# Performance work log

Hardware: AMD Instinct MI355X
Metric: run time of the kernel (lower is better)

The kernel has to match this reference:

```python
import functools
import jax, jax.numpy as jnp
from jax import lax

D_MODEL = 1024
BATCH = 2
SEQ = 8192
DEPTH = 2
DEC_BATCH = 128
DEC_SEQ = 4
PAST_LEN = 16384

HEAD_DIM = 64
MIX_WIDTH = D_MODEL
MEM_HEADS = 4
MEM_WIDTH = MEM_HEADS * HEAD_DIM
MAIN_WIDTH = MIX_WIDTH - MEM_WIDTH
RWKV_HEADS = MAIN_WIDTH // HEAD_DIM
DECAY_LORA = 64
AAA_LORA = 64
GATE_LORA = 128
RWKV_COLS = 3 * MAIN_WIDTH + DECAY_LORA + AAA_LORA + GATE_LORA
A_IN_COLS = RWKV_COLS + MEM_WIDTH
SWA_Q_HEADS = MAIN_WIDTH // HEAD_DIM
SWA_KV_HEADS = 4
SWA_GROUP = SWA_Q_HEADS // SWA_KV_HEADS
KV_WIDTH = SWA_KV_HEADS * HEAD_DIM
WINDOW = 128
BLOCK = 128
N_MEM = 256
D_FF = 4 * D_MODEL
N_A = DEPTH // 2
N_B = DEPTH - N_A
ROPE_THETA = 10000.0
NORM_EPS = 1e-6
LNX_EPS = 6.4e-4
L2_EPS = 1e-12
ATTN_SCALE = HEAD_DIM ** -0.5


def rms_norm(x, g):
    xf = x.astype(jnp.float32)
    y = xf * lax.rsqrt(jnp.mean(xf * xf, axis=-1, keepdims=True) + NORM_EPS)
    return (y * g.astype(jnp.float32)).astype(x.dtype)


def rope(x, pos):
    half = HEAD_DIM // 2
    freqs = jnp.power(ROPE_THETA, -jnp.arange(half, dtype=jnp.float32) / half)
    ang = pos.astype(jnp.float32)[:, None] * freqs[None, :]
    cos, sin = jnp.cos(ang)[:, None, :], jnp.sin(ang)[:, None, :]
    xf = x.astype(jnp.float32)
    x1, x2 = xf[..., :half], xf[..., half:]
    return jnp.concatenate([x1 * cos - x2 * sin, x2 * cos + x1 * sin], axis=-1).astype(x.dtype)


def wkv_scan(r, w, k, v, a, b, S0):
    def step(S, inp):
        r_t, w_t, k_t, v_t, a_t, b_t = inp
        sa = jnp.einsum('bhij,bhj->bhi', S, a_t)
        S = S * w_t[:, :, None, :] + sa[..., None] * b_t[:, :, None, :] + v_t[..., None] * k_t[:, :, None, :]
        return S, jnp.einsum('bhij,bhj->bhi', S, r_t)
    xs = tuple(jnp.moveaxis(t, 1, 0) for t in (r, w, k, v, a, b))
    S, ys = lax.scan(step, S0, xs)
    return jnp.moveaxis(ys, 0, 1), S


def rwkv_time_mix(p, shift_prev, wkv_prev, mu, w_w2, w0, w_a2, a0, w_g2, k_k, k_a, r_k, lnx_w, lnx_b):
    B, T, _ = p.shape
    f32 = jnp.float32
    pf = p.astype(f32)
    prev = jnp.concatenate([shift_prev.astype(f32)[:, None], pf[:, :-1]], axis=1)
    ps = pf + (prev - pf) * mu.astype(f32)
    i1, i2, i3 = MAIN_WIDTH, 2 * MAIN_WIDTH, 3 * MAIN_WIDTH
    i4, i5 = i3 + DECAY_LORA, i3 + DECAY_LORA + AAA_LORA
    r, k, v, wd, ad, gd = jnp.split(ps, [i1, i2, i3, i4, i5], axis=-1)
    w_log = -jax.nn.softplus(-(w0.astype(f32) + jnp.tanh(wd) @ w_w2.astype(f32))) - 0.5
    decay = jnp.exp(-jnp.exp(w_log))
    a = jax.nn.sigmoid(a0.astype(f32) + ad @ w_a2.astype(f32))
    g = jax.nn.sigmoid(gd) @ w_g2.astype(f32)
    hs = lambda t: t.reshape(B, T, RWKV_HEADS, HEAD_DIM)
    kk = hs(k * k_k.astype(f32))
    kk = kk / jnp.maximum(jnp.linalg.norm(kk, axis=-1, keepdims=True), L2_EPS)
    k = k * (1.0 + (a - 1.0) * k_a.astype(f32))
    r_h, k_h, v_h, a_h = hs(r), hs(k), hs(v), hs(a)
    y, wkv = wkv_scan(r_h, hs(decay), k_h, v_h, -kk, kk * a_h, wkv_prev.astype(f32))
    mean = jnp.mean(y, axis=-1, keepdims=True)
    var = jnp.mean(jnp.square(y - mean), axis=-1, keepdims=True)
    y = ((y - mean) * lax.rsqrt(var + LNX_EPS)).reshape(B, T, MAIN_WIDTH) * lnx_w.astype(f32) + lnx_b.astype(f32)
    bonus = jnp.sum(r_h * k_h * r_k.astype(f32), axis=-1, keepdims=True) * v_h
    out = (y + bonus.reshape(B, T, MAIN_WIDTH)) * g
    return out.astype(p.dtype), p[:, -1], wkv.astype(wkv_prev.dtype)


def memory_kv(mem, g_norm, w_kv, g_knorm):
    B, M, _ = mem.shape
    kv = rms_norm(mem, g_norm) @ w_kv
    k = rms_norm(kv[..., :MEM_WIDTH].reshape(B, M, MEM_HEADS, HEAD_DIM), g_knorm)
    v = kv[..., MEM_WIDTH:].reshape(B, M, MEM_HEADS, HEAD_DIM)
    return k, v


def memory_attention(q, g_qnorm, mem_k, mem_v):
    B, T, _ = q.shape
    qh = rms_norm(q.reshape(B, T, MEM_HEADS, HEAD_DIM), g_qnorm)
    s = jnp.einsum('bthd,bmhd->bhtm', qh, mem_k, preferred_element_type=jnp.float32) * ATTN_SCALE
    p = jax.nn.softmax(s, axis=-1).astype(mem_v.dtype)
    return jnp.einsum('bhtm,bmhd->bthd', p, mem_v).reshape(B, T, MEM_WIDTH)


def sink_attention(q, k, v, mask, sinks):
    s = jnp.einsum('...qhgd,...khd->...hgqk', q, k, preferred_element_type=jnp.float32) * ATTN_SCALE
    s = jnp.where(mask[..., None, None, :, :], s, -jnp.inf)
    sink = sinks.astype(jnp.float32).reshape(SWA_KV_HEADS, SWA_GROUP, 1, 1)
    m = jnp.maximum(jnp.max(s, axis=-1, keepdims=True), sink)
    p = jnp.exp(s - m)
    p = p / (jnp.sum(p, axis=-1, keepdims=True) + jnp.exp(sink - m))
    return jnp.einsum('...hgqk,...khd->...qhgd', p.astype(v.dtype), v)


def swa_prompt_context(k, v):
    B, T = k.shape[:2]
    nb = T // BLOCK
    def band(t):
        tr = jnp.concatenate([jnp.zeros_like(t[:, :BLOCK]), t], axis=1)
        tr = tr.reshape(B, nb + 1, BLOCK, SWA_KV_HEADS, HEAD_DIM)
        return jnp.concatenate([tr[:, :-1], tr[:, 1:]], axis=2)
    kb, vb = band(k), band(v)
    blk = jnp.arange(nb)[:, None] * BLOCK
    qpos = blk + jnp.arange(BLOCK)[None, :]
    kpos = blk - BLOCK + jnp.arange(2 * BLOCK)[None, :]
    rel = qpos[:, :, None] - kpos[:, None, :]
    mask = (rel >= 0) & (rel < WINDOW) & (kpos[:, None, :] >= 0)
    def attend(q, sinks):
        qb = q.reshape(B, nb, BLOCK, SWA_KV_HEADS, SWA_GROUP, HEAD_DIM)
        return sink_attention(qb, kb, vb, mask, sinks).reshape(B, T, MAIN_WIDTH)
    win = min(WINDOW, T)
    return attend, k[:, T - win:], v[:, T - win:]


def swa_sample_context(k, v, k_buf, v_buf):
    B, T = k.shape[:2]
    W = k_buf.shape[1]
    kc = jnp.concatenate([k_buf.astype(k.dtype), k], axis=1)
    vc = jnp.concatenate([v_buf.astype(v.dtype), v], axis=1)
    qpos = PAST_LEN + jnp.arange(T)
    kpos = PAST_LEN - W + jnp.arange(W + T)
    rel = qpos[:, None] - kpos[None, :]
    mask = (rel >= 0) & (rel < WINDOW)
    def attend(q, sinks):
        qh = q.reshape(B, T, SWA_KV_HEADS, SWA_GROUP, HEAD_DIM)
        return sink_attention(qh, kc, vc, mask, sinks).reshape(B, T, MAIN_WIDTH)
    return attend, kc[:, T:], vc[:, T:]


def trunk(x, pos, mem_k, mem_v, shift0, wkv0, make_swa, *, norm_mix, norm_mlp, w_out, w_up, w_down,
          mem_qnorm, w_in_a, shift_mu, w_w2, w0, w_a2, a0, w_g2, k_k, k_a, r_k, lnx_w, lnx_b,
          w_in_b, swa_qnorm, sinks, kv_norm, w_kv, swa_knorm):
    B, T, _ = x.shape
    h = x
    new_shift, new_wkv = [], []
    attend = k_state = v_state = None
    for l in range(DEPTH):
        hn = rms_norm(h, norm_mix[l])
        if l < N_A:
            proj = hn @ w_in_a[l]
            main, sh, st = rwkv_time_mix(proj[..., :RWKV_COLS], shift0[l], wkv0[l], shift_mu[l], w_w2[l],
                                         w0[l], w_a2[l], a0[l], w_g2[l], k_k[l], k_a[l], r_k[l],
                                         lnx_w[l], lnx_b[l])
            new_shift.append(sh)
            new_wkv.append(st)
            q_mem = proj[..., RWKV_COLS:]
        else:
            j = l - N_A
            proj = hn @ w_in_b[j]
            q = rms_norm(proj[..., :MAIN_WIDTH].reshape(B, T, SWA_Q_HEADS, HEAD_DIM), swa_qnorm[j])
            main = attend(rope(q, pos), sinks[j])
            q_mem = proj[..., MAIN_WIDTH:]
        mem_o = memory_attention(q_mem, mem_qnorm[l], mem_k[l], mem_v[l])
        h = h + jnp.concatenate([main, mem_o], axis=-1) @ w_out[l]
        hn = rms_norm(h, norm_mlp[l])
        h = h + jnp.square(jax.nn.relu(hn @ w_up[l])) @ w_down[l]
        if l == N_A - 1:
            kv = rms_norm(h, kv_norm) @ w_kv
            k_sh = rope(rms_norm(kv[..., :KV_WIDTH].reshape(B, T, SWA_KV_HEADS, HEAD_DIM), swa_knorm), pos)
            v_sh = kv[..., KV_WIDTH:].reshape(B, T, SWA_KV_HEADS, HEAD_DIM)
            attend, k_state, v_state = make_swa(k_sh, v_sh)
    return h, jnp.stack(new_shift), jnp.stack(new_wkv), k_state, v_state


def setup_inputs(seed: int = 0) -> dict:
    key = jax.random.key(seed)
    ks = iter(jax.random.split(key, 48))
    def nrm(shape, scale=1.0):
        return jax.random.normal(next(ks), shape, jnp.float32) * scale
    def gain(shape):
        return 1.0 + nrm(shape, 0.05)
    def unif(shape, lo, hi):
        return jax.random.uniform(next(ks), shape, jnp.float32, lo, hi)
    win = min(WINDOW, PAST_LEN)
    return {
        "x_prompt": nrm((BATCH, SEQ, D_MODEL)),
        "x_sample": nrm((DEC_BATCH, DEC_SEQ, D_MODEL)),
        "state_rwkv_shift": nrm((N_A, DEC_BATCH, RWKV_COLS)),
        "state_rwkv_wkv": nrm((N_A, DEC_BATCH, RWKV_HEADS, HEAD_DIM, HEAD_DIM), 0.5),
        "cache_swa_k": nrm((DEC_BATCH, win, SWA_KV_HEADS, HEAD_DIM)),
        "cache_swa_v": nrm((DEC_BATCH, win, SWA_KV_HEADS, HEAD_DIM)),
        "cache_mem_k": nrm((DEPTH, DEC_BATCH, N_MEM, MEM_HEADS, HEAD_DIM)),
        "cache_mem_v": nrm((DEPTH, DEC_BATCH, N_MEM, MEM_HEADS, HEAD_DIM)),
        "mem_prompt": nrm((BATCH, N_MEM, D_MODEL)),
        "norm_mix": gain((DEPTH, D_MODEL)),
        "norm_mlp": gain((DEPTH, D_MODEL)),
        "w_out": nrm((DEPTH, MIX_WIDTH, D_MODEL), MIX_WIDTH ** -0.5),
        "w_up": nrm((DEPTH, D_MODEL, D_FF), D_MODEL ** -0.5),
        "w_down": nrm((DEPTH, D_FF, D_MODEL), D_FF ** -0.5),
        "mem_norm": gain((DEPTH, D_MODEL)),
        "w_mem_kv": nrm((DEPTH, D_MODEL, 2 * MEM_WIDTH), D_MODEL ** -0.5),
        "mem_qnorm": gain((DEPTH, HEAD_DIM)),
        "mem_knorm": gain((DEPTH, HEAD_DIM)),
        "w_in_a": nrm((N_A, D_MODEL, A_IN_COLS), D_MODEL ** -0.5),
        "shift_mu": unif((N_A, RWKV_COLS), 0.0, 1.0),
        "w_w2": nrm((N_A, DECAY_LORA, MAIN_WIDTH), 0.1),
        "w0": unif((N_A, MAIN_WIDTH), -6.5, -1.5),
        "w_a2": nrm((N_A, AAA_LORA, MAIN_WIDTH), AAA_LORA ** -0.5),
        "a0": nrm((N_A, MAIN_WIDTH), 0.1),
        "w_g2": nrm((N_A, GATE_LORA, MAIN_WIDTH), GATE_LORA ** -0.5),
        "k_k": 0.85 + nrm((N_A, MAIN_WIDTH), 0.05),
        "k_a": gain((N_A, MAIN_WIDTH)),
        "r_k": nrm((N_A, RWKV_HEADS, HEAD_DIM), 0.1),
        "lnx_w": gain((N_A, MAIN_WIDTH)),
        "lnx_b": nrm((N_A, MAIN_WIDTH), 0.02),
        "w_in_b": nrm((N_B, D_MODEL, MIX_WIDTH), D_MODEL ** -0.5),
        "swa_qnorm": gain((N_B, HEAD_DIM)),
        "sinks": nrm((N_B, SWA_Q_HEADS)),
# ... rest of the reference not shown
```

## Files before the change

kernel.hip:

```cpp
#include <hip/hip_runtime.h>
#include <cstdio>
#include <cstdint>
namespace pg8 {
#define PG8_LAS __attribute__((address_space(3)))
typedef unsigned short bf16_t;
typedef short bf16x8 __attribute__((ext_vector_type(8)));
typedef float f32x4 __attribute__((ext_vector_type(4)));
typedef unsigned u32x4 __attribute__((ext_vector_type(4)));
constexpr int BM = 256, BK = 64, HALF = 128, HTB = HALF * BK * 2  , STAGE_BYTES = 8 * HTB, NXCD = 8, WGM = 8;

__host__ __device__ __forceinline__ int lds_byte(int r, int c) { const int st = (r >> 4) * 2 + (c >> 5), rr = r & 15, cc = c & 31, ob = rr * 64 + cc * 2; return st * 1024 + (ob ^ (((ob >> 9) & 1) << 5)); }
__host__ __device__ __forceinline__ void stage_rc(int b, int& R, int& C) { const int st = b / 1024, sb = b % 1024, swz = sb ^ (((sb >> 9) & 1) << 5); R = (st >> 1) * 16 + swz / 64; C = (st & 1) * 32 + (swz % 64) / 2; }
__host__ __device__ __forceinline__ int perm32(int rho) { const int n = rho >> 4, i = rho & 15; return 8 * (i >> 2) + 4 * n + (i & 3); }

struct Unit { int pm, pn; };
struct Gemm { const bf16_t* A; const bf16_t* Bt; int M, N, K; };

struct StaticOrder {
    int nM, nN, nwg, G, c;
    __host__ __device__ void init(int M, int N, int G_, int c_) { nM = M / BM; nN = N / BM; nwg = nM * nN; G = G_; c = c_; }
    __host__ __device__ bool next(int i, Unit& u) const {
        const long L = (long)i * G + c; if (L >= nwg) return false;
        int wgid = (int)L; { const int q = nwg / NXCD, r = nwg % NXCD, xcd = wgid % NXCD, off = wgid / NXCD; wgid = (xcd < r ? xcd * (q + 1) : r * (q + 1) + (xcd - r) * q) + off; }
        const int nig = WGM * nN, gid = wgid / nig, fm = gid * WGM, gsz = (nM - fm) < WGM ? (nM - fm) : WGM;
        u.pm = fm + ((wgid % nig) % gsz); u.pn = (wgid % nig) / gsz; return true;
    }
    __device__ __forceinline__ void a_ready(const Unit&) const {}
    __device__ __forceinline__ void done(const Unit&) const {}
};


typedef float f32x2_t __attribute__((ext_vector_type(2))); typedef __bf16 bf16x2_t __attribute__((ext_vector_type(2)));
__device__ __forceinline__ unsigned cvt_pk_bf16(float lo, float hi) { f32x2_t v = {lo, hi}; bf16x2_t b = __builtin_convertvector(v, bf16x2_t); return __builtin_bit_cast(unsigned, b); }
__device__ __forceinline__ u32x4 pack8(f32x4 v0, f32x4 v1) { u32x4 w; w.x = cvt_pk_bf16(v0[0], v0[1]); w.y = cvt_pk_bf16(v0[2], v0[3]); w.z = cvt_pk_bf16(v1[0], v1[1]); w.w = cvt_pk_bf16(v1[2], v1[3]); return w; }

template <int M> __device__ __forceinline__ float swz_xor(float v) { return __int_as_float(__builtin_amdgcn_ds_swizzle(__float_as_int(v), (M << 10) | 0x1f)); }
__device__ __forceinline__ float add_x32(float v) { auto r = __builtin_amdgcn_permlane32_swap(__float_as_uint(v), __float_as_uint(v), false, false); return __uint_as_float(r[0]) + __uint_as_float(r[1]); }
__device__ __forceinline__ float max_x32(float v) { auto r = __builtin_amdgcn_permlane32_swap(__float_as_uint(v), __float_as_uint(v), false, false); return fmaxf(__uint_as_float(r[0]), __uint_as_float(r[1])); }
__device__ __forceinline__ float add_x16(float v) { return v + swz_xor<16>(v); }
__device__ __forceinline__ float hsum4(f32x4 a) { return (a[0] + a[1]) + (a[2] + a[3]); }
// ... 11 lines not shown
        const int row0 = u.pm * BM + wr * 64 + fr, col0 = u.pn * BM + wc * 32 + 8 * fq;
#pragma unroll
        for (int ai = 0; ai < 2; ++ai)
#pragma unroll
            for (int m = 0; m < 4; ++m) { const int row = row0 + ai * HALF + m * 16; const float rs = row_rstd(ssq, row); bf16_t* rowp = O + (size_t)row * ldc + col0;
#pragma unroll
                for (int bj = 0; bj < 2; ++bj) { f32x4 v0 = acc[ai][bj][m][0] * rs, v1 = acc[ai][bj][m][1] * rs;
                    if (ACT == 1) {
#pragma unroll
                        for (int e = 0; e < 4; ++e) { const float a = fmaxf(v0[e], 0.f), b = fmaxf(v1[e], 0.f); v0[e] = a * a; v1[e] = b * b; } }
                    *(u32x4*)(rowp + bj * HALF) = pack8(v0, v1); } }
    }
};
struct EpiResid {
    static constexpr bool PERM = true, AFTER_DRAIN = false;
    const float* base; const float* base2; int split; float* out; bf16_t* hb; float* ssq_out;
    __device__ __forceinline__ void operator()(const f32x4 (&acc)[2][2][4][2], const Unit& u, int wr, int wc, int fr_, int fq_) const {
        int fr = fr_, fq = fq_; asm volatile("" : "+v"(fr), "+v"(fq));
        const int row0 = u.pm * BM + wr * 64 + fr, col0 = u.pn * BM + wc * 32 + 8 * fq;
#pragma unroll
        for (int ai = 0; ai < 2; ++ai)
#pragma unroll
            for (int m = 0; m < 4; ++m) { const int row = row0 + ai * HALF + m * 16;
                const float* bp = (row < split ? base + (size_t)row * 1024 : base2 + (size_t)(row - split) * 1024) + col0;
                float* op = out + (size_t)row * 1024 + col0; float ss = 0.f;
#pragma unroll
                for (int bj = 0; bj < 2; ++bj) { const f32x4 b0 = *(const f32x4*)(bp + bj * HALF), b1 = *(const f32x4*)(bp + bj * HALF + 4);
                    const f32x4 h0 = b0 + acc[ai][bj][m][0], h1 = b1 + acc[ai][bj][m][1];
                    *(f32x4*)(op + bj * HALF) = h0; *(f32x4*)(op + bj * HALF + 4) = h1;
                    if (hb) *(u32x4*)(hb + (size_t)row * 1024 + col0 + bj * HALF) = pack8(h0, h1);
                    ss += hsum4(h0 * h0) + hsum4(h1 * h1); }
                if (ssq_out) { ss = add_x16(ss); ss = add_x32(ss); if (fq == 0) ssq_out[(size_t)row * 16 + u.pn * 4 + wc] = ss; }
                if (m & 1) asm volatile("" ::: "memory"); }
    }
};
template <class Epi, class Sched, bool ALIGN_EPI = false, bool SP2 = false>
__device__ __forceinline__ void gemm_phase(PG8_LAS unsigned char* lds, const Gemm g, const Sched& S, const Epi& E, int wid_in, int lane_in) {
    const int wid = wid_in, lane = lane_in, tid = wid * 64 + lane, wr = wid >> 2, wc = wid & 3, fr = lane & 15, fq = lane >> 4;
    const int K = g.K, nt = K / BK;
    unsigned voffA[2], voffB[2];
#pragma unroll
    for (int i = 0; i < 2; ++i) { int R, C; stage_rc(tid * 16 + i * 8192, R, C); const int Rb = Epi::PERM ? ((R & ~31) + perm32(R & 31)) : R;
        voffA[i] = (unsigned)(R * K + C) * 2u; voffB[i] = (unsigned)(Rb * K + C) * 2u; }
    const size_t kstep = (size_t)(BK * 2);
    const size_t hstep = (size_t)HALF * K * 2;
    const size_t tstep = 2 * hstep;
    const unsigned ldsw = (unsigned)wid * 1024u;
    const int aoff = lds_byte(wr * 64 + fr, fq * 8), boff = lds_byte(wc * 32 + fr, fq * 8);
#define PG8_SA(b, h) (((b) * 2 + (h)) * HTB)
#define PG8_SB(b, h) ((4 + (b) * 2 + (h)) * HTB)
#define PG8_STAGE(bufoff, gbase, voff) do { _Pragma("unroll") for (int _i = 0; _i < 2; ++_i) \
        __builtin_amdgcn_global_load_lds((const unsigned*)((const char*)(gbase) + (voff)[_i]), (PG8_LAS unsigned*)(lds + (bufoff) + ldsw + _i * 8192), 16, 0, 0); } while (0)
#define PG8_LDA(dst, b, h) do { _Pragma("unroll") for (int m = 0; m < 4; ++m) _Pragma("unroll") for (int k = 0; k < 2; ++k) dst[m][k] = *(const PG8_LAS bf16x8*)(lds + PG8_SA(b, h) + aoff + m * 2048 + k * 1024); } while (0)
#define PG8_LDB(dst, b, h) do { _Pragma("unroll") for (int n = 0; n < 2; ++n) _Pragma("unroll") for (int k = 0; k < 2; ++k) dst[n][k] = *(const PG8_LAS bf16x8*)(lds + PG8_SB(b, h) + boff + n * 2048 + k * 1024); } while (0)
// ... 3 lines not shown
#define PG8_WAIT_L(n) asm volatile("s_waitcnt lgkmcnt(" #n ")" ::: "memory")
#define PG8_BAR __builtin_amdgcn_s_barrier()
#define PG8_SCHED __builtin_amdgcn_sched_barrier(0)
    Unit cur, nxt; int ui = 0;
    if (!S.next(0, cur)) return;
    f32x4 acc[2][2][4][2];
#pragma unroll
    for (int a = 0; a < 2; ++a)
#pragma unroll
        for (int b = 0; b < 2; ++b)
#pragma unroll
            for (int m = 0; m < 4; ++m)
#pragma unroll
                for (int n = 0; n < 2; ++n) acc[a][b][m][n] = (f32x4){0.f, 0.f, 0.f, 0.f};
    bf16x8 At[4][2], B0[2][2], B1[2][2];
    const char* cA = (const char*)g.A + (size_t)cur.pm * tstep; const char* cB = (const char*)g.Bt + (size_t)cur.pn * tstep;
    S.a_ready(cur);
    if constexpr (SP2) {
        PG8_STAGE(PG8_SB(0, 0), cB, voffB); PG8_STAGE(PG8_SB(0, 1), cB + hstep, voffB); PG8_STAGE(PG8_SA(0, 0), cA, voffA); PG8_STAGE(PG8_SA(0, 1), cA + hstep, voffA);
        if (wr == 1) PG8_BAR;
        PG8_WAIT_V(2); PG8_BAR;
        PG8_STAGE(PG8_SB(1, 0), cB + kstep, voffB); PG8_STAGE(PG8_SA(1, 0), cA + kstep, voffA); PG8_STAGE(PG8_SB(1, 1), cB + hstep + kstep, voffB);
        PG8_WAIT_V(6); PG8_BAR;
    } else {
        PG8_STAGE(PG8_SB(0, 0), cB, voffB); PG8_STAGE(PG8_SA(0, 0), cA, voffA); PG8_STAGE(PG8_SB(0, 1), cB + hstep, voffB); PG8_STAGE(PG8_SA(0, 1), cA + hstep, voffA);
        if (wr == 1) PG8_BAR;
        PG8_WAIT_V(4); PG8_BAR;
        PG8_STAGE(PG8_SB(1, 0), cB + kstep, voffB); PG8_STAGE(PG8_SA(1, 0), cA + kstep, voffA); PG8_STAGE(PG8_SB(1, 1), cB + hstep + kstep, voffB);
        PG8_WAIT_V(6); PG8_BAR;
    }
    for (;;) {
        const bool has_next = S.next(ui + 1, nxt);
        const char* nA = has_next ? (const char*)g.A + (size_t)nxt.pm * tstep : cA; const char* nB = has_next ? (const char*)g.Bt + (size_t)nxt.pn * tstep : cB;
        for (int t = 0; t < nt; t += 2) {
            const bool last = (t == nt - 2);
            const char* a1 = cA + (size_t)(t + 1) * kstep;
            const char* a2 = last ? nA : cA + (size_t)(t + 2) * kstep; const char* b2 = last ? nB : cB + (size_t)(t + 2) * kstep;
            const char* a3 = a2 + kstep; const char* b3 = b2 + kstep;
            if (last && has_next) S.a_ready(nxt);
            if constexpr (SP2) {
            PG8_LDB(B0, 0, 0); PG8_LDB(B1, 0, 1); PG8_SCHED; PG8_LDA(At, 0, 0); PG8_STAGE(PG8_SA(1, 1), a1 + hstep, voffA);
            PG8_WAIT_V(8); PG8_WAIT_L(0); PG8_BAR; PG8_MMA(0, 0, At, B0); PG8_MMA(0, 1, At, B1); PG8_BAR; PG8_SCHED;
            PG8_LDA(At, 0, 1); PG8_STAGE(PG8_SB(0, 0), b2, voffB); PG8_STAGE(PG8_SB(0, 1), b2 + hstep, voffB); PG8_STAGE(PG8_SA(0, 0), a2, voffA);
            PG8_WAIT_V(8); PG8_WAIT_L(0); PG8_BAR; PG8_MMA(1, 0, At, B0); PG8_MMA(1, 1, At, B1); PG8_BAR; PG8_SCHED;
            PG8_LDB(B0, 1, 0); PG8_LDB(B1, 1, 1); PG8_SCHED; PG8_LDA(At, 1, 0); PG8_STAGE(PG8_SA(0, 1), a2 + hstep, voffA);
            PG8_WAIT_V(8); PG8_WAIT_L(0); PG8_BAR; PG8_MMA(0, 0, At, B0); PG8_MMA(0, 1, At, B1); PG8_BAR; PG8_SCHED;
            PG8_LDA(At, 1, 1); PG8_STAGE(PG8_SB(1, 0), b3, voffB); PG8_STAGE(PG8_SB(1, 1), b3 + hstep, voffB); PG8_STAGE(PG8_SA(1, 0), a3, voffA);
            PG8_WAIT_V(8); PG8_WAIT_L(0); PG8_BAR; PG8_MMA(1, 0, At, B0); PG8_MMA(1, 1, At, B1); PG8_BAR; PG8_SCHED;
// ... 75 lines not shown
constexpr size_t WS_ROPE = WS_WG2 + (size_t)768 * 128 * 2;
constexpr size_t WS_SSQ = al256(WS_ROPE + (size_t)8196 * 64 * 4);
constexpr size_t WS_SSQM = WS_SSQ + (size_t)R * 16 * 4;
constexpr size_t WS_MB = WS_SSQM + (size_t)512 * 16 * 4;
constexpr size_t WS_MK = WS_MB + (size_t)512 * DM * 2;
constexpr size_t WS_MVT = WS_MK + (size_t)2 * 2 * 4 * 256 * 64 * 2;
constexpr size_t WS_HB = WS_MVT + (size_t)2 * 2 * 4 * 256 * 64 * 2;
constexpr size_t WS_MIX = WS_HB + (size_t)R * DM * 2;
constexpr size_t WS_BIG = WS_MIX + (size_t)R * DM * 2;
constexpr size_t WS_PROJ = WS_BIG;
constexpr size_t WS_REC = WS_PROJ + (size_t)R * NCOLA * 2;
constexpr size_t REC_BYTES = 5 * 8192;
constexpr size_t WS_END0 = WS_REC + (size_t)NUNIT * REC_BYTES;
constexpr size_t WS_H = WS_BIG;
constexpr size_t WS_END1 = WS_H + (size_t)R * FF * 2;
constexpr size_t WS_Q1 = WS_BIG;
constexpr size_t WS_K1 = WS_Q1 + (size_t)R * DM * 2;
constexpr size_t WS_V1 = WS_K1 + (size_t)R * 256 * 2;
constexpr size_t WS_VT1 = WS_V1 + (size_t)R * 256 * 2;
constexpr size_t WS_END = WS_END0 > WS_END1 ? WS_END0 : WS_END1;
static_assert(WS_VT1 + (size_t)2 * 4 * 64 * 8192 * 2 <= WS_END, "ws map");
constexpr int CW_BAR = 4096;
constexpr int RING_OFF = 0, RING_BYTES = 131072, PREP_HALF = 73728, LDSCTL_OFF = 147456, MISC_OFF = LDSCTL_OFF + 320, WTOT_OFF = LDSCTL_OFF + 1024, LDS_BYTES = LDSCTL_OFF + 4096;

#define GAS __attribute__((address_space(1)))
#define LAS __attribute__((address_space(3)))
typedef unsigned short bf16;
typedef unsigned v4u __attribute__((ext_vector_type(4)));
typedef unsigned v2u __attribute__((ext_vector_type(2)));
typedef float f32x4 __attribute__((ext_vector_type(4)));
typedef float f32x16 __attribute__((ext_vector_type(16)));
typedef short bf16x8 __attribute__((ext_vector_type(8)));
typedef short bf16x4 __attribute__((ext_vector_type(4)));
typedef GAS unsigned gu32;
#define RLX_AGENT __ATOMIC_RELAXED, __HIP_MEMORY_SCOPE_AGENT
#define LDS_WAIT() asm volatile("s_waitcnt lgkmcnt(0)" ::: "memory")
// ... 249 lines not shown
    P0_JOB(F.in[I_WG2], 128, 768, (bf16*)(ws + WS_WG2), 0, false, nullptr);
#undef P0_JOB
    for (int m = gw; m < R; m += NGW) { const float* xr = m < RP ? F.in[I_XP] + (size_t)m * DM : F.in[I_XS] + (size_t)(m - RP) * DM;
        row_to_bf16_ssq(xr, (bf16*)(ws + WS_HB) + (size_t)m * DM, (float*)(ws + WS_SSQ) + (size_t)m * 16, F.lane); }
    for (int m = gw; m < 512; m += NGW) row_to_bf16_ssq(F.in[I_MEMP] + (size_t)m * DM, (bf16*)(ws + WS_MB) + (size_t)m * DM, (float*)(ws + WS_SSQM) + (size_t)m * 16, F.lane);
    { const int gt = F.vcu * NWAVES * 64 + F.tid, NGT = F.G * NWAVES * 64; float* rt = (float*)(ws + WS_ROPE);
      for (int i = gt; i < 8196 * 32; i += NGT) { const int p = i >> 5, f = i & 31; const float pos = (float)(p < 8192 ? p : 16384 + (p - 8192));
          double fq_ = 1.0; for (int k = 0; k < f; ++k) fq_ *= 0.74989420933245582730; const float ang = pos * (float)fq_; const double rev = (double)ang * 0.15915494309189535; const float fr = (float)(rev - floor(rev));
          rt[2 * i] = __builtin_amdgcn_cosf(fr); rt[2 * i + 1] = __builtin_amdgcn_sinf(fr); } }
    { const int gt = F.vcu * NWAVES * 64 + F.tid, NGT = F.G * NWAVES * 64; const int per = 124 * 256 / 4;
      for (int i = gt; i < SB * per; i += NGT) { const int b = i / per, r = i % per;
          ((GAS f32x4*)(F.out + O_SSK + (size_t)b * 128 * 256))[r] = ((const GAS f32x4*)(F.in[I_CSK] + (size_t)b * 128 * 256 + 4 * 256))[r];
          ((GAS f32x4*)(F.out + O_SSV + (size_t)b * 128 * 256))[r] = ((const GAS f32x4*)(F.in[I_CSV] + (size_t)b * 128 * 256 + 4 * 256))[r]; } }
}

constexpr int LSTR = 144, SLOT = 64 * LSTR;
__device__ __forceinline__ int rec_index(int chunk, int h) { return ((chunk >> 7) * NH + h) * 128 + (chunk & 127); }
constexpr int REC_PT = 0, REC_QS = 8192, REC_RY = 16384, REC_YL = 24576, REC_BV = 32768;
__device__ __forceinline__ bf16x8 lfrag(const LAS unsigned char* m, int row, int k) { return *(const LAS bf16x8*)(m + row * LSTR + k * 2); }
__device__ __forceinline__ void mm_strip(f32x4 (&acc)[4], const LAS unsigned char* X, const LAS unsigned char* Y, int w, int c, int g) {
#pragma unroll
    for (int ks = 0; ks < 2; ++ks) { const bf16x8 a = lfrag(X, 16 * w + c, 32 * ks + 8 * g);
#pragma unroll
        for (int n = 0; n < 4; ++n) acc[n] = mfma16(a, lfrag(Y, 16 * n + c, 32 * ks + 8 * g), acc[n]); }
}
__device__ __forceinline__ void mm_strip2(f32x4 (&acc0)[4], f32x4 (&acc1)[4], const LAS unsigned char* X, const LAS unsigned char* Y0, const LAS unsigned char* Y1, int w, int c, int g) {
#pragma unroll
    for (int ks = 0; ks < 2; ++ks) { const bf16x8 a = lfrag(X, 16 * w + c, 32 * ks + 8 * g);
#pragma unroll
        for (int n = 0; n < 4; ++n) { acc0[n] = mfma16(a, lfrag(Y0, 16 * n + c, 32 * ks + 8 * g), acc0[n]); acc1[n] = mfma16(a, lfrag(Y1, 16 * n + c, 32 * ks + 8 * g), acc1[n]); } }
// ... 451 lines not shown
    small_attn<12, true>(ql, sc, 136, k1, v1, 256, 128, k2, v2, 256, 4, F.in[I_SINKS] + kvh * 3, (bf16*)(F.ws + WS_MIX) + (size_t)(RP + b * ST) * DM + kvh * 3 * 64, DM, lane);
}

constexpr int N_PHASES = 13;
template <int PM> __global__ void __launch_bounds__(NWAVES * 64, 2) yoco_fwd(Args args) {
    extern __shared__ __attribute__((aligned(16))) unsigned char lds[];
    Frame F;
    F.lds = (LAS unsigned char*)lds; F.lds_g = lds;
    F.wave = __builtin_amdgcn_readfirstlane((int)threadIdx.x >> 6); F.lane = mk_lane(); F.tid = F.wave * 64 + F.lane;
    F.G = gridDim.x; { const int bx = blockIdx.x; F.vcu = (F.G % 8 == 0) ? (bx % 8) * (F.G / 8) + bx / 8 : bx; }
    F.in = args.in; F.out = args.out; F.ws = args.ws; F.ctl = (gu32*)(args.ws + WS_CTL);
    for (int u = F.tid; u < (LDS_BYTES - LDSCTL_OFF) / 4; u += NWAVES * 64) ((LAS unsigned*)(F.lds + LDSCTL_OFF))[u] = 0u;
    __syncthreads();
    const int lo = args.ph_lo, hi = args.ph_hi;
    XcdBarrier bar; bar.wave0 = F.wave == 0; bar.bar = (unsigned*)(F.ctl + CW_BAR); bar.x = 0; bar.st = nullptr;
    if (hi - lo > 1) bar = xcd_barrier_post((unsigned*)(F.ctl + CW_BAR), (volatile LAS unsigned*)(F.lds + MISC_OFF) + 8, F.wave == 0);
#define IN(k) (((PM >> (k)) & 1) && lo <= (k) && (k) < hi)
#ifndef MK_DUP
#define MK_DUP -1
#endif
#define PH_REP(k) ((MK_DUP == (k)) ? 2 : 1)
#define SEAM(k) do { if (IN(k) && IN((k) + 1)) xcd_barrier(bar); } while (0)
    const int gw = F.vcu * NWAVES + F.wave, NGW = F.G * NWAVES;
#define SSQ ((float*)(F.ws + WS_SSQ))
#define HB ((bf16*)(F.ws + WS_HB))
#define MIX ((bf16*)(F.ws + WS_MIX))
#define HH ((bf16*)(F.ws + WS_H))
#define PHASE_BEGIN() do { int z_ = 0; unsigned char* ws_ = args.ws; float* out_ = args.out; asm volatile("" : "+s"(z_), "+s"(ws_), "+s"(out_)); F.in = args.in + z_; F.ws = ws_; F.out = out_; \
                           F.lane = mk_lane(); F.tid = F.wave * 64 + F.lane; } while (0)

    if (IN(0)) for (int rep_ = 0; rep_ < PH_REP(0); ++rep_) { PHASE_BEGIN(); p0_prologue(F); } SEAM(0);

    if (IN(1)) for (int rep_ = 0; rep_ < PH_REP(1); ++rep_) { PHASE_BEGIN();
        { pg8::Gemm g{HB, (const bf16*)(F.ws + WS_WA), R, NCOLA, DM}; pg8::StaticOrder S; S.init(R, NCOLA, F.G, (int)blockIdx.x);
          pg8::EpiScaleBf16<0> E{(bf16*)(F.ws + WS_PROJ), NCOLA, SSQ};
          pg8::gemm_phase<pg8::EpiScaleBf16<0>, pg8::StaticOrder, true, true>(F.lds + RING_OFF, g, S, E, F.wave, F.lane); }
#ifndef NO_MEMKV
        { pg8::Gemm g{(const bf16*)(F.ws + WS_MB), (const bf16*)(F.ws + WS_WM), 512, 1024, DM}; pg8::StaticOrder S; S.init(512, 1024, F.G, (int)blockIdx.x);
          pg8::EpiMemKV E{F.ws, F.out, F.in[I_MKN]};
          pg8::gemm_phase<pg8::EpiMemKV, pg8::StaticOrder, true, true>(F.lds + RING_OFF, g, S, E, F.wave, F.lane); }
#endif
    } SEAM(1);

    if (IN(2)) for (int rep_ = 0; rep_ < ((MK_DUP == 2 || (MK_DUP >= 20 && MK_DUP < 30)) ? 2 : 1); ++rep_) { PHASE_BEGIN();
        const int half = F.wave >> 2; const int gw = F.vcu * NWAVES + F.wave, NGW = F.G * NWAVES;
        LAS unsigned char* hb = F.lds + half * PREP_HALF; LAS float* wtot = (LAS float*)(F.lds + WTOT_OFF + half * 1024);
        const int slim = (rep_ == 1 && MK_DUP == 21) ? 3 : (rep_ == 1 && MK_DUP == 22) ? 5 : 99;
        if (!(rep_ == 1 && MK_DUP == 20)) for (int pi = F.vcu; pi < NUNIT / 2; pi += F.G) rwkv_prep_unit(F, 2 * pi + half, hb, wtot, slim);
        if (!(rep_ == 1 && (MK_DUP == 21 || MK_DUP == 22))) for (int t = gw; t < SB * NH + 2; t += NGW) {
            if (t < SB * NH) rwkv_sample_task(F, t);
            else { const int b = t - SB * NH; const bf16* lr = (const bf16*)(F.ws + WS_PROJ) + (size_t)(b * T + T - 1) * NCOLA; float* o = F.out + O_PSHIFT + (size_t)b * RWKV_COLS;
                for (int q = F.lane; q < RWKV_COLS; q += 64) o[q] = bf2f(lr[q]); } }
    } SEAM(2);

    if (IN(3)) for (int rep_ = 0; rep_ < ((MK_DUP == 30 || MK_DUP == 31) ? 2 : 1); ++rep_) { PHASE_BEGIN();
        const int nscan = NB * NH * 4;
        if (F.vcu < nscan) { if (F.wave == 0 && (rep_ == 0 || MK_DUP == 31)) rwkv_scan_chain(F, F.vcu >> 2, F.vcu & 3); }
        else if (rep_ == 0 || MK_DUP == 30) { const int ow = (F.vcu - nscan) * NWAVES + F.wave, NOW = (F.G - nscan) * NWAVES; LAS float* wl = (LAS float*)(F.lds + F.wave * 12288);
            for (int t = ow; t < 2048 + 512; t += NOW) { if (t < 2048) memattn_prompt_task(F, 0, t); else memattn_sample_task(F, 0, t - 2048, wl); } }
    } SEAM(3);

    if (IN(4)) for (int rep_ = 0; rep_ < PH_REP(4); ++rep_) { PHASE_BEGIN(); for (int it = gw; it < NUNIT * 4; it += NGW) rwkv_yout_item(F, it); } SEAM(4);

    if (IN(5)) for (int rep_ = 0; rep_ < PH_REP(5); ++rep_) { PHASE_BEGIN(); pg8::Gemm g{MIX, (const bf16*)(F.ws + WS_WOUT), R, DM, DM}; pg8::StaticOrder S; S.init(R, DM, F.G, (int)blockIdx.x);
        pg8::EpiResid E{F.in[I_XP], F.in[I_XS], RP, F.out + O_Y, HB, SSQ};
        pg8::gemm_phase<pg8::EpiResid, pg8::StaticOrder, true, true>(F.lds + RING_OFF, g, S, E, F.wave, F.lane); } SEAM(5);
    if (IN(6)) for (int rep_ = 0; rep_ < PH_REP(6); ++rep_) { PHASE_BEGIN(); pg8::Gemm g{HB, (const bf16*)(F.ws + WS_WUP), R, FF, DM}; pg8::StaticOrder S; S.init(R, FF, F.G, (int)blockIdx.x);
        pg8::EpiScaleBf16<1> E{HH, FF, SSQ};
        pg8::gemm_phase<pg8::EpiScaleBf16<1>, pg8::StaticOrder, true, true>(F.lds + RING_OFF, g, S, E, F.wave, F.lane); } SEAM(6);
    if (IN(7)) for (int rep_ = 0; rep_ < PH_REP(7); ++rep_) { PHASE_BEGIN(); pg8::Gemm g{HH, (const bf16*)(F.ws + WS_WDN), R, DM, FF}; pg8::StaticOrder S; S.init(R, DM, F.G, (int)blockIdx.x);
        pg8::EpiResid E{F.out + O_Y, F.out + O_Y + (size_t)RP * DM, RP, F.out + O_Y, HB, SSQ};
        pg8::gemm_phase<pg8::EpiResid, pg8::StaticOrder, true, true>(F.lds + RING_OFF, g, S, E, F.wave, F.lane); } SEAM(7);

    if (IN(8)) for (int rep_ = 0; rep_ < PH_REP(8); ++rep_) { PHASE_BEGIN(); pg8::Gemm g{HB, (const bf16*)(F.ws + WS_WB), R, NCOLB, DM}; pg8::StaticOrder S; S.init(R, NCOLB, F.G, (int)blockIdx.x);
        pg8::EpiL1 E{F.ws, F.out, F.in[I_QN], F.in[I_MQN] + 64, F.in[I_KN]};
        pg8::gemm_phase<pg8::EpiL1, pg8::StaticOrder, true, true>(F.lds + RING_OFF, g, S, E, F.wave, F.lane); } SEAM(8);

    if (IN(9)) for (int rep_ = 0; rep_ < PH_REP(9); ++rep_) { PHASE_BEGIN(); LAS float* wl = (LAS float*)(F.lds + F.wave * 12288);
        for (int t = gw; t < 6144 + 2048 + 512 + 512; t += NGW) {
            if (t < 6144) swa_prompt_task(F, t); else if (t < 8192) memattn_prompt_task(F, 1, t - 6144);
            else if (t < 8704) swa_sample_task(F, t - 8192, wl); else memattn_sample_task(F, 1, t - 8704, wl); }
    } SEAM(9);

    if (IN(10)) for (int rep_ = 0; rep_ < PH_REP(10); ++rep_) { PHASE_BEGIN(); pg8::Gemm g{MIX, (const bf16*)(F.ws + WS_WOUT) + (size_t)DM * DM, R, DM, DM}; pg8::StaticOrder S; S.init(R, DM, F.G, (int)blockIdx.x);
        pg8::EpiResid E{F.out + O_Y, F.out + O_Y + (size_t)RP * DM, RP, F.out + O_Y, HB, SSQ};
        pg8::gemm_phase<pg8::EpiResid, pg8::StaticOrder, true, true>(F.lds + RING_OFF, g, S, E, F.wave, F.lane); } SEAM(10);
    if (IN(11)) for (int rep_ = 0; rep_ < PH_REP(11); ++rep_) { PHASE_BEGIN(); pg8::Gemm g{HB, (const bf16*)(F.ws + WS_WUP) + (size_t)DM * FF, R, FF, DM}; pg8::StaticOrder S; S.init(R, FF, F.G, (int)blockIdx.x);
        pg8::EpiScaleBf16<1> E{HH, FF, SSQ};
        pg8::gemm_phase<pg8::EpiScaleBf16<1>, pg8::StaticOrder, true, true>(F.lds + RING_OFF, g, S, E, F.wave, F.lane); } SEAM(11);
    if (IN(12)) for (int rep_ = 0; rep_ < PH_REP(12); ++rep_) { PHASE_BEGIN(); pg8::Gemm g{HH, (const bf16*)(F.ws + WS_WDN) + (size_t)DM * FF, R, DM, FF}; pg8::StaticOrder S; S.init(R, DM, F.G, (int)blockIdx.x);
        pg8::EpiResid E{F.out + O_Y, F.out + O_Y + (size_t)RP * DM, RP, F.out + O_Y, nullptr, nullptr};
        pg8::gemm_phase<pg8::EpiResid, pg8::StaticOrder, true, true>(F.lds + RING_OFF, g, S, E, F.wave, F.lane); }
#undef IN
#undef SEAM
#undef SSQ
#undef HB
#undef MIX
#undef HH
#undef PHASE_BEGIN
}

template <int PM> static void launch_pm(int grid, hipStream_t stream, const Args& a) { hipLaunchKernelGGL(yoco_fwd<PM>, dim3(grid), dim3(NWAVES * 64), LDS_BYTES, stream, a); }
template <int PM> static bool set_lds() { return hipFuncSetAttribute((const void*)yoco_fwd<PM>, hipFuncAttributeMaxDynamicSharedMemorySize, LDS_BYTES) == hipSuccess; }
extern "C" void kernel_launch(void* const* d_in, const int* in_sizes, int n_in, void* d_out, int out_size, void* d_ws, size_t ws_size, hipStream_t stream) {
    static int grid = 0;
    if (grid == 0) {
        if (n_in != N_IN || (size_t)out_size != O_END || ws_size < WS_END) { fprintf(stderr, "kernel_launch: unexpected shapes (n_in %d, out %d, ws %zu < %zu)\n", n_in, out_size, ws_size, (size_t)WS_END); grid = -1; return; }
// ... 26 lines not shown
```

Measured before the change: 1.751 ms.

## Split-K the sample-row tiles of residual GEMMs with slab reduction

The residual GEMMs (W_out and FFN down, both layers) now use a TailOrder schedule. Prompt tiles (pm<64) run full-K as before, while the 4 sample-row tiles (512 rows × 4 N-tiles) are split along K into 4 or 16 slices. Each slice writes fp32 partials to a workspace slab, and a finalize pass sums the slices plus the residual and writes y, the bf16 copy and the row sum-of-squares. The aim is to fill the tail of the GEMM phase, where a few long sample tiles left most CUs idle. The cost is slab traffic, an extra grid barrier per reduction, and the barrier now always being set up.

```diff
diff --git a/kernel.hip b/kernel.hip
--- a/kernel.hip
+++ b/kernel.hip
@@ -13,17 +13,31 @@
 __host__ __device__ __forceinline__ void stage_rc(int b, int& R, int& C) { const int st = b / 1024, sb = b % 1024, swz = sb ^ (((sb >> 9) & 1) << 5); R = (st >> 1) * 16 + swz / 64; C = (st & 1) * 32 + (swz % 64) / 2; }
 __host__ __device__ __forceinline__ int perm32(int rho) { const int n = rho >> 4, i = rho & 15; return 8 * (i >> 2) + 4 * n + (i & 3); }
 
-struct Unit { int pm, pn; };
+struct Unit { int pm, pn, kt0, nt; };
 struct Gemm { const bf16_t* A; const bf16_t* Bt; int M, N, K; };
 
 struct StaticOrder {
-    int nM, nN, nwg, G, c;
-    __host__ __device__ void init(int M, int N, int G_, int c_) { nM = M / BM; nN = N / BM; nwg = nM * nN; G = G_; c = c_; }
+    int nM, nN, nwg, G, c, ntf;
+    __host__ __device__ void init(int M, int N, int G_, int c_, int K_) { nM = M / BM; nN = N / BM; nwg = nM * nN; G = G_; c = c_; ntf = K_ / BK; }
     __host__ __device__ bool next(int i, Unit& u) const {
         const long L = (long)i * G + c; if (L >= nwg) return false;
         int wgid = (int)L; { const int q = nwg / NXCD, r = nwg % NXCD, xcd = wgid % NXCD, off = wgid / NXCD; wgid = (xcd < r ? xcd * (q + 1) : r * (q + 1) + (xcd - r) * q) + off; }
         const int nig = WGM * nN, gid = wgid / nig, fm = gid * WGM, gsz = (nM - fm) < WGM ? (nM - fm) : WGM;
-        u.pm = fm + ((wgid % nig) % gsz); u.pn = (wgid % nig) / gsz; return true;
+        u.pm = fm + ((wgid % nig) % gsz); u.pn = (wgid % nig) / gsz; u.kt0 = 0; u.nt = ntf; return true;
+    }
+    __device__ __forceinline__ void a_ready(const Unit&) const {}
+    __device__ __forceinline__ void done(const Unit&) const {}
+};
+struct TailOrder {
+    StaticOrder P; int S, ntf;
+    __host__ __device__ void init(int G_, int c_, int K_, int S_) { P.init(64 * BM, 4 * BM, G_, c_, K_); S = S_; ntf = K_ / BK; }
+    __host__ __device__ bool next(int i, Unit& u) const {
+        const long L = (long)i * P.G + P.c; if (L >= 256 + 8 * S) return false;
+        const int Li = (int)L; const bool prm = Li < 256;
+        const int w0 = prm ? Li : 0, wg = (w0 % NXCD) * (256 / NXCD) + w0 / NXCD, nig = WGM * 4, gid = wg / nig, fm = gid * WGM;
+        const int pmP = fm + ((wg % nig) % WGM), pnP = (wg % nig) / WGM;
+        const int Ls = prm ? 0 : Li - 256, tile = Ls / S, sl = Ls % S, nts = ntf / S;
+        u.pm = prm ? pmP : 64 + (tile >> 2); u.pn = prm ? pnP : (tile & 3); u.nt = prm ? ntf : nts; u.kt0 = prm ? 0 : sl * nts; return true;
     }
     __device__ __forceinline__ void a_ready(const Unit&) const {}
     __device__ __forceinline__ void done(const Unit&) const {}
@@ -65,9 +79,19 @@
 };
 struct EpiResid {
     static constexpr bool PERM = true, AFTER_DRAIN = false;
-    const float* base; const float* base2; int split; float* out; bf16_t* hb; float* ssq_out;
+    const float* base; const float* base2; int split; float* out; bf16_t* hb; float* ssq_out; float* slab; int S;
     __device__ __forceinline__ void operator()(const f32x4 (&acc)[2][2][4][2], const Unit& u, int wr, int wc, int fr_, int fq_) const {
         int fr = fr_, fq = fq_; asm volatile("" : "+v"(fr), "+v"(fq));
+        if (slab && u.pm >= 64) {
+            float* sp = slab + ((size_t)((((u.pm - 64) << 2) + u.pn) * S + u.kt0 / u.nt) << 16) + (size_t)(wr * 64 + fr) * 256 + wc * 32 + 8 * fq;
+#pragma unroll
+            for (int ai = 0; ai < 2; ++ai)
+#pragma unroll
+                for (int m = 0; m < 4; ++m)
+#pragma unroll
+                    for (int bj = 0; bj < 2; ++bj) { float* p = sp + (size_t)(ai * HALF + m * 16) * 256 + bj * HALF; *(f32x4*)p = acc[ai][bj][m][0]; *(f32x4*)(p + 4) = acc[ai][bj][m][1]; }
+            return;
+        }
         const int row0 = u.pm * BM + wr * 64 + fr, col0 = u.pn * BM + wc * 32 + 8 * fq;
 #pragma unroll
         for (int ai = 0; ai < 2; ++ai)
@@ -88,7 +112,7 @@
 template <class Epi, class Sched, bool ALIGN_EPI = false, bool SP2 = false>
 __device__ __forceinline__ void gemm_phase(PG8_LAS unsigned char* lds, const Gemm g, const Sched& S, const Epi& E, int wid_in, int lane_in) {
     const int wid = wid_in, lane = lane_in, tid = wid * 64 + lane, wr = wid >> 2, wc = wid & 3, fr = lane & 15, fq = lane >> 4;
-    const int K = g.K, nt = K / BK;
+    const int K = g.K;
     unsigned voffA[2], voffB[2];
 #pragma unroll
     for (int i = 0; i < 2; ++i) { int R, C; stage_rc(tid * 16 + i * 8192, R, C); const int Rb = Epi::PERM ? ((R & ~31) + perm32(R & 31)) : R;
@@ -122,7 +146,7 @@
 #pragma unroll
                 for (int n = 0; n < 2; ++n) acc[a][b][m][n] = (f32x4){0.f, 0.f, 0.f, 0.f};
     bf16x8 At[4][2], B0[2][2], B1[2][2];
-    const char* cA = (const char*)g.A + (size_t)cur.pm * tstep; const char* cB = (const char*)g.Bt + (size_t)cur.pn * tstep;
+    const char* cA = (const char*)g.A + (size_t)cur.pm * tstep + (size_t)cur.kt0 * kstep; const char* cB = (const char*)g.Bt + (size_t)cur.pn * tstep + (size_t)cur.kt0 * kstep;
     S.a_ready(cur);
     if constexpr (SP2) {
         PG8_STAGE(PG8_SB(0, 0), cB, voffB); PG8_STAGE(PG8_SB(0, 1), cB + hstep, voffB); PG8_STAGE(PG8_SA(0, 0), cA, voffA); PG8_STAGE(PG8_SA(0, 1), cA + hstep, voffA);
@@ -139,7 +163,8 @@
     }
     for (;;) {
         const bool has_next = S.next(ui + 1, nxt);
-        const char* nA = has_next ? (const char*)g.A + (size_t)nxt.pm * tstep : cA; const char* nB = has_next ? (const char*)g.Bt + (size_t)nxt.pn * tstep : cB;
+        const char* nA = has_next ? (const char*)g.A + (size_t)nxt.pm * tstep + (size_t)nxt.kt0 * kstep : cA; const char* nB = has_next ? (const char*)g.Bt + (size_t)nxt.pn * tstep + (size_t)nxt.kt0 * kstep : cB;
+        const int nt = cur.nt;
         for (int t = 0; t < nt; t += 2) {
             const bool last = (t == nt - 2);
             const char* a1 = cA + (size_t)(t + 1) * kstep;
@@ -245,12 +270,14 @@
 constexpr size_t WS_END0 = WS_REC + (size_t)NUNIT * REC_BYTES;
 constexpr size_t WS_H = WS_BIG;
 constexpr size_t WS_END1 = WS_H + (size_t)R * FF * 2;
+constexpr size_t WS_SLAB = WS_BIG + ((size_t)160 << 20);
+constexpr int S_K1 = 4, S_K4 = 16;
 constexpr size_t WS_Q1 = WS_BIG;
 constexpr size_t WS_K1 = WS_Q1 + (size_t)R * DM * 2;
 constexpr size_t WS_V1 = WS_K1 + (size_t)R * 256 * 2;
 constexpr size_t WS_VT1 = WS_V1 + (size_t)R * 256 * 2;
 constexpr size_t WS_END = WS_END0 > WS_END1 ? WS_END0 : WS_END1;
-static_assert(WS_VT1 + (size_t)2 * 4 * 64 * 8192 * 2 <= WS_END, "ws map");
+static_assert(WS_VT1 + (size_t)2 * 4 * 64 * 8192 * 2 <= WS_END && WS_END1 <= WS_SLAB && WS_SLAB + ((size_t)32 << 20) <= WS_END, "ws map");
 constexpr int CW_BAR = 4096;
 constexpr int RING_OFF = 0, RING_BYTES = 131072, PREP_HALF = 73728, LDSCTL_OFF = 147456, MISC_OFF = LDSCTL_OFF + 320, WTOT_OFF = LDSCTL_OFF + 1024, LDS_BYTES = LDSCTL_OFF + 4096;
 
@@ -530,6 +557,18 @@
           ((GAS f32x4*)(F.out + O_SSV + (size_t)b * 128 * 256))[r] = ((const GAS f32x4*)(F.in[I_CSV] + (size_t)b * 128 * 256 + 4 * 256))[r]; } }
 }
 
+__device__ __forceinline__ void finalize_sample(Frame& F, const float* base  , int S, bool want_hb) {
+    const int gw = F.vcu * NWAVES + F.wave, NGW = F.G * NWAVES; const float* slab = (const float*)(F.ws + WS_SLAB);
+    for (int rs = gw; rs < RS; rs += NGW) { const int row = RP + rs, tile0 = (rs >> 8) << 2, r = rs & 255; float ss = 0.f;
+#pragma unroll
+        for (int pn = 0; pn < 4; ++pn) { f32x4 h = *(const GAS f32x4*)(base + (size_t)rs * DM + pn * 256 + 4 * F.lane);
+            for (int s = 0; s < S; ++s) h += *(const GAS f32x4*)(slab + ((size_t)((tile0 + pn) * S + s) << 16) + r * 256 + 4 * F.lane);
+            *(GAS f32x4*)(F.out + O_Y + (size_t)row * DM + pn * 256 + 4 * F.lane) = h;
+            if (want_hb) *(GAS v2u*)((bf16*)(F.ws + WS_HB) + (size_t)row * DM + pn * 256 + 4 * F.lane) = pack4(h);
+            ss += (h[0] * h[0] + h[1] * h[1]) + (h[2] * h[2] + h[3] * h[3]); }
+        if (want_hb) { ss = wave_sum(ss); if (F.lane < 16) ((float*)(F.ws + WS_SSQ))[(size_t)row * 16 + F.lane] = F.lane == 0 ? ss : 0.f; } }
+}
+
 constexpr int LSTR = 144, SLOT = 64 * LSTR;
 __device__ __forceinline__ int rec_index(int chunk, int h) { return ((chunk >> 7) * NH + h) * 128 + (chunk & 127); }
 constexpr int REC_PT = 0, REC_QS = 8192, REC_RY = 16384, REC_YL = 24576, REC_BV = 32768;
@@ -1011,7 +1050,7 @@
     __syncthreads();
     const int lo = args.ph_lo, hi = args.ph_hi;
     XcdBarrier bar; bar.wave0 = F.wave == 0; bar.bar = (unsigned*)(F.ctl + CW_BAR); bar.x = 0; bar.st = nullptr;
-    if (hi - lo > 1) bar = xcd_barrier_post((unsigned*)(F.ctl + CW_BAR), (volatile LAS unsigned*)(F.lds + MISC_OFF) + 8, F.wave == 0);
+    bar = xcd_barrier_post((unsigned*)(F.ctl + CW_BAR), (volatile LAS unsigned*)(F.lds + MISC_OFF) + 8, F.wave == 0);
 #define IN(k) (((PM >> (k)) & 1) && lo <= (k) && (k) < hi)
 #ifndef MK_DUP
 #define MK_DUP -1
@@ -1029,11 +1068,11 @@
     if (IN(0)) for (int rep_ = 0; rep_ < PH_REP(0); ++rep_) { PHASE_BEGIN(); p0_prologue(F); } SEAM(0);
 
     if (IN(1)) for (int rep_ = 0; rep_ < PH_REP(1); ++rep_) { PHASE_BEGIN();
-        { pg8::Gemm g{HB, (const bf16*)(F.ws + WS_WA), R, NCOLA, DM}; pg8::StaticOrder S; S.init(R, NCOLA, F.G, (int)blockIdx.x);
+        { pg8::Gemm g{HB, (const bf16*)(F.ws + WS_WA), R, NCOLA, DM}; pg8::StaticOrder S; S.init(R, NCOLA, F.G, (int)blockIdx.x, DM);
           pg8::EpiScaleBf16<0> E{(bf16*)(F.ws + WS_PROJ), NCOLA, SSQ};
           pg8::gemm_phase<pg8::EpiScaleBf16<0>, pg8::StaticOrder, true, true>(F.lds + RING_OFF, g, S, E, F.wave, F.lane); }
 #ifndef NO_MEMKV
-        { pg8::Gemm g{(const bf16*)(F.ws + WS_MB), (const bf16*)(F.ws + WS_WM), 512, 1024, DM}; pg8::StaticOrder S; S.init(512, 1024, F.G, (int)blockIdx.x);
+        { pg8::Gemm g{(const bf16*)(F.ws + WS_MB), (const bf16*)(F.ws + WS_WM), 512, 1024, DM}; pg8::StaticOrder S; S.init(512, 1024, F.G, (int)blockIdx.x, DM);
           pg8::EpiMemKV E{F.ws, F.out, F.in[I_MKN]};
           pg8::gemm_phase<pg8::EpiMemKV, pg8::StaticOrder, true, true>(F.lds + RING_OFF, g, S, E, F.wave, F.lane); }
 #endif
@@ -1059,17 +1098,19 @@
 
     if (IN(4)) for (int rep_ = 0; rep_ < PH_REP(4); ++rep_) { PHASE_BEGIN(); for (int it = gw; it < NUNIT * 4; it += NGW) rwkv_yout_item(F, it); } SEAM(4);
 
-    if (IN(5)) for (int rep_ = 0; rep_ < PH_REP(5); ++rep_) { PHASE_BEGIN(); pg8::Gemm g{MIX, (const bf16*)(F.ws + WS_WOUT), R, DM, DM}; pg8::StaticOrder S; S.init(R, DM, F.G, (int)blockIdx.x);
-        pg8::EpiResid E{F.in[I_XP], F.in[I_XS], RP, F.out + O_Y, HB, SSQ};
-        pg8::gemm_phase<pg8::EpiResid, pg8::StaticOrder, true, true>(F.lds + RING_OFF, g, S, E, F.wave, F.lane); } SEAM(5);
-    if (IN(6)) for (int rep_ = 0; rep_ < PH_REP(6); ++rep_) { PHASE_BEGIN(); pg8::Gemm g{HB, (const bf16*)(F.ws + WS_WUP), R, FF, DM}; pg8::StaticOrder S; S.init(R, FF, F.G, (int)blockIdx.x);
+    if (IN(5)) for (int rep_ = 0; rep_ < PH_REP(5); ++rep_) { PHASE_BEGIN(); pg8::Gemm g{MIX, (const bf16*)(F.ws + WS_WOUT), R, DM, DM}; pg8::TailOrder S; S.init(F.G, (int)blockIdx.x, DM, S_K1);
+        pg8::EpiResid E{F.in[I_XP], F.in[I_XS], RP, F.out + O_Y, HB, SSQ, (float*)(F.ws + WS_SLAB), S_K1};
+        pg8::gemm_phase<pg8::EpiResid, pg8::TailOrder, true, true>(F.lds + RING_OFF, g, S, E, F.wave, F.lane); } SEAM(5);
+    if (IN(6)) for (int rep_ = 0; rep_ < PH_REP(6); ++rep_) { PHASE_BEGIN(); finalize_sample(F, F.in[I_XS], S_K1, true); xcd_barrier(bar);
+        pg8::Gemm g{HB, (const bf16*)(F.ws + WS_WUP), R, FF, DM}; pg8::StaticOrder S; S.init(R, FF, F.G, (int)blockIdx.x, DM);
         pg8::EpiScaleBf16<1> E{HH, FF, SSQ};
         pg8::gemm_phase<pg8::EpiScaleBf16<1>, pg8::StaticOrder, true, true>(F.lds + RING_OFF, g, S, E, F.wave, F.lane); } SEAM(6);
-    if (IN(7)) for (int rep_ = 0; rep_ < PH_REP(7); ++rep_) { PHASE_BEGIN(); pg8::Gemm g{HH, (const bf16*)(F.ws + WS_WDN), R, DM, FF}; pg8::StaticOrder S; S.init(R, DM, F.G, (int)blockIdx.x);
-        pg8::EpiResid E{F.out + O_Y, F.out + O_Y + (size_t)RP * DM, RP, F.out + O_Y, HB, SSQ};
-        pg8::gemm_phase<pg8::EpiResid, pg8::StaticOrder, true, true>(F.lds + RING_OFF, g, S, E, F.wave, F.lane); } SEAM(7);
-
-    if (IN(8)) for (int rep_ = 0; rep_ < PH_REP(8); ++rep_) { PHASE_BEGIN(); pg8::Gemm g{HB, (const bf16*)(F.ws + WS_WB), R, NCOLB, DM}; pg8::StaticOrder S; S.init(R, NCOLB, F.G, (int)blockIdx.x);
+    if (IN(7)) for (int rep_ = 0; rep_ < PH_REP(7); ++rep_) { PHASE_BEGIN(); pg8::Gemm g{HH, (const bf16*)(F.ws + WS_WDN), R, DM, FF}; pg8::TailOrder S; S.init(F.G, (int)blockIdx.x, FF, S_K4);
+        pg8::EpiResid E{F.out + O_Y, F.out + O_Y + (size_t)RP * DM, RP, F.out + O_Y, HB, SSQ, (float*)(F.ws + WS_SLAB), S_K4};
+        pg8::gemm_phase<pg8::EpiResid, pg8::TailOrder, true, true>(F.lds + RING_OFF, g, S, E, F.wave, F.lane); } SEAM(7);
+
+    if (IN(8)) for (int rep_ = 0; rep_ < PH_REP(8); ++rep_) { PHASE_BEGIN(); finalize_sample(F, F.out + O_Y + (size_t)RP * DM, S_K4, true); xcd_barrier(bar);
+        pg8::Gemm g{HB, (const bf16*)(F.ws + WS_WB), R, NCOLB, DM}; pg8::StaticOrder S; S.init(R, NCOLB, F.G, (int)blockIdx.x, DM);
         pg8::EpiL1 E{F.ws, F.out, F.in[I_QN], F.in[I_MQN] + 64, F.in[I_KN]};
         pg8::gemm_phase<pg8::EpiL1, pg8::StaticOrder, true, true>(F.lds + RING_OFF, g, S, E, F.wave, F.lane); } SEAM(8);
 
@@ -1079,15 +1120,17 @@
             else if (t < 8704) swa_sample_task(F, t - 8192, wl); else memattn_sample_task(F, 1, t - 8704, wl); }
     } SEAM(9);
 
-    if (IN(10)) for (int rep_ = 0; rep_ < PH_REP(10); ++rep_) { PHASE_BEGIN(); pg8::Gemm g{MIX, (const bf16*)(F.ws + WS_WOUT) + (size_t)DM * DM, R, DM, DM}; pg8::StaticOrder S; S.init(R, DM, F.G, (int)blockIdx.x);
-        pg8::EpiResid E{F.out + O_Y, F.out + O_Y + (size_t)RP * DM, RP, F.out + O_Y, HB, SSQ};
-        pg8::gemm_phase<pg8::EpiResid, pg8::StaticOrder, true, true>(F.lds + RING_OFF, g, S, E, F.wave, F.lane); } SEAM(10);
-    if (IN(11)) for (int rep_ = 0; rep_ < PH_REP(11); ++rep_) { PHASE_BEGIN(); pg8::Gemm g{HB, (const bf16*)(F.ws + WS_WUP) + (size_t)DM * FF, R, FF, DM}; pg8::StaticOrder S; S.init(R, FF, F.G, (int)blockIdx.x);
+    if (IN(10)) for (int rep_ = 0; rep_ < PH_REP(10); ++rep_) { PHASE_BEGIN(); pg8::Gemm g{MIX, (const bf16*)(F.ws + WS_WOUT) + (size_t)DM * DM, R, DM, DM}; pg8::TailOrder S; S.init(F.G, (int)blockIdx.x, DM, S_K1);
+        pg8::EpiResid E{F.out + O_Y, F.out + O_Y + (size_t)RP * DM, RP, F.out + O_Y, HB, SSQ, (float*)(F.ws + WS_SLAB), S_K1};
+        pg8::gemm_phase<pg8::EpiResid, pg8::TailOrder, true, true>(F.lds + RING_OFF, g, S, E, F.wave, F.lane); } SEAM(10);
+    if (IN(11)) for (int rep_ = 0; rep_ < PH_REP(11); ++rep_) { PHASE_BEGIN(); finalize_sample(F, F.out + O_Y + (size_t)RP * DM, S_K1, true); xcd_barrier(bar);
+        pg8::Gemm g{HB, (const bf16*)(F.ws + WS_WUP) + (size_t)DM * FF, R, FF, DM}; pg8::StaticOrder S; S.init(R, FF, F.G, (int)blockIdx.x, DM);
         pg8::EpiScaleBf16<1> E{HH, FF, SSQ};
         pg8::gemm_phase<pg8::EpiScaleBf16<1>, pg8::StaticOrder, true, true>(F.lds + RING_OFF, g, S, E, F.wave, F.lane); } SEAM(11);
-    if (IN(12)) for (int rep_ = 0; rep_ < PH_REP(12); ++rep_) { PHASE_BEGIN(); pg8::Gemm g{HH, (const bf16*)(F.ws + WS_WDN) + (size_t)DM * FF, R, DM, FF}; pg8::StaticOrder S; S.init(R, DM, F.G, (int)blockIdx.x);
-        pg8::EpiResid E{F.out + O_Y, F.out + O_Y + (size_t)RP * DM, RP, F.out + O_Y, nullptr, nullptr};
-        pg8::gemm_phase<pg8::EpiResid, pg8::StaticOrder, true, true>(F.lds + RING_OFF, g, S, E, F.wave, F.lane); }
+    if (IN(12)) for (int rep_ = 0; rep_ < PH_REP(12); ++rep_) { PHASE_BEGIN(); pg8::Gemm g{HH, (const bf16*)(F.ws + WS_WDN) + (size_t)DM * FF, R, DM, FF}; pg8::TailOrder S; S.init(F.G, (int)blockIdx.x, FF, S_K4);
+        pg8::EpiResid E{F.out + O_Y, F.out + O_Y + (size_t)RP * DM, RP, F.out + O_Y, nullptr, nullptr, (float*)(F.ws + WS_SLAB), S_K4};
+        pg8::gemm_phase<pg8::EpiResid, pg8::TailOrder, true, true>(F.lds + RING_OFF, g, S, E, F.wave, F.lane);
+        xcd_barrier(bar); finalize_sample(F, F.out + O_Y + (size_t)RP * DM, S_K4, false); }
 #undef IN
 #undef SEAM
 #undef SSQ
```

Measured after the change: 1.647 ms. 1.06x faster.
